# Kernel tuning notes

Hardware: AMD Instinct MI355X
Metric: run time of the kernel (lower is better)

The kernel has to match this reference:

```python
import jax, jax.numpy as jnp
from jax import lax


D_MODEL = 2048
BATCH = 32
SEQ = 256
DEPTH = 2
DEC_BATCH = 8
DEC_SEQ = 2048

GRID_W = 64
BRANCH = D_MODEL // 2
N_SLICES = 6
N_DIR = 2
N_EVEN = (DEPTH + 1) // 2
N_ODD = DEPTH // 2
LRU_HEADS = 8
LRU_HEAD_DIM = BRANCH // LRU_HEADS
LRU_CONV = 4
LRU_C = 8.0
RET_HEADS = 8
RET_HEAD_DIM = BRANCH // RET_HEADS
RET_CHUNK = 128
FOURIER_GROUPS = 4
SCONV = 3
ROPE_BASE = 10000.0
EPS = 1e-6


def rmsnorm(x, g):
    xf = x.astype(jnp.float32)
    y = xf * lax.rsqrt(jnp.mean(xf * xf, axis=-1, keepdims=True) + EPS)
    return (y * g.astype(jnp.float32)).astype(x.dtype)


def modulation(cond, ada_w, ada_b):
    m = jax.nn.silu(cond) @ ada_w + ada_b
    shift, scale, gate = jnp.split(m[:, None, :], 3, axis=-1)
    return shift, scale, gate


def dwconv(x, w, pad_lo, pad_hi):
    return lax.conv_general_dilated(
        x, w.astype(x.dtype)[:, None, :], window_strides=(1,), padding=[(pad_lo, pad_hi)],
        dimension_numbers=('NWC', 'WIO', 'NWC'), feature_group_count=x.shape[-1])


def grid_rope(n_tokens):
    rows = n_tokens // GRID_W
    row = jnp.repeat(jnp.arange(rows, dtype=jnp.float32), GRID_W)
    col = jnp.tile(jnp.arange(GRID_W, dtype=jnp.float32), rows)
    n_freq = RET_HEAD_DIM // 4
    freqs = ROPE_BASE ** (-jnp.arange(n_freq, dtype=jnp.float32) / n_freq)
    ang = jnp.concatenate([row[:, None] * freqs, col[:, None] * freqs], axis=-1)
    return jnp.cos(ang), jnp.sin(ang)


def apply_rope(x, cos, sin):
    x1, x2 = jnp.split(x, 2, axis=-1)
    cs, sn = cos[:, None, :], sin[:, None, :]
    return jnp.concatenate([x1 * cs - x2 * sn, x1 * sn + x2 * cs], axis=-1)


def linear_scan(a, b, h0):
    def comb(l, r):
        return l[0] * r[0], r[0] * l[1] + r[1]
    a_cum, h = lax.associative_scan(comb, (a, b), axis=1)
    return h + a_cum * h0[:, None, :]


def rglru_dir(u, h0, lam, w_r, b_r, w_i, b_i):
    bsz, t, w = u.shape
    uh = u.reshape(bsz, t, LRU_HEADS, LRU_HEAD_DIM)
    r = jax.nn.sigmoid(jnp.einsum('bthi,hij->bthj', uh, w_r).reshape(bsz, t, w) + b_r)
    i = jax.nn.sigmoid(jnp.einsum('bthi,hij->bthj', uh, w_i).reshape(bsz, t, w) + b_i)
    log_a = -LRU_C * r * jax.nn.softplus(-lam.astype(jnp.float32))
    a = jnp.exp(log_a)
    norm_in = jnp.sqrt(-jnp.expm1(2.0 * log_a))
    h = linear_scan(a, norm_in * (i * u), h0)
    return h, h[:, -1]


def lru_mixer(xa, h0s, conv_w, conv_b, lam, w_r, b_r, w_i, b_i):
    u = (dwconv(xa, conv_w, 2, 1) + conv_b).astype(jnp.float32)
    h0s = h0s.astype(jnp.float32)
    hf, sf = rglru_dir(u, h0s[:, 0], lam[0], w_r[0], b_r[0], w_i[0], b_i[0])
    hb, sb = rglru_dir(jnp.flip(u, 1), h0s[:, 1], lam[1], w_r[1], b_r[1], w_i[1], b_i[1])
    return hf + jnp.flip(hb, 1), jnp.stack([sf, sb], axis=1)


def retention_dir(q, k, v, s0, log_g):
    bsz, nh, t, d = q.shape
    n_chunks = t // RET_CHUNK
    idx = jnp.arange(RET_CHUNK, dtype=jnp.float32)
    diff = idx[:, None] - idx[None, :]
    mask = jnp.where(diff >= 0, jnp.exp(log_g[:, None, None] * jnp.maximum(diff, 0.0)), 0.0)
    q_dec = jnp.exp(log_g[:, None] * (idx + 1.0))[..., None]
    k_dec = jnp.exp(log_g[:, None] * (RET_CHUNK - 1.0 - idx))[..., None]
    chunk_dec = jnp.exp(log_g * RET_CHUNK)[:, None, None]

    def to_chunks(z):
        return z.reshape(bsz, nh, n_chunks, RET_CHUNK, d).transpose(2, 0, 1, 3, 4)

    def step(s, qkv):
        qi, ki, vi = qkv
        scores = jnp.einsum('bhid,bhjd->bhij', qi, ki) * mask
        o = jnp.einsum('bhij,bhje->bhie', scores, vi) + jnp.einsum('bhid,bhde->bhie', qi * q_dec, s)
        s = s * chunk_dec + jnp.einsum('bhjd,bhje->bhde', ki * k_dec, vi)
        return s, o

    s_fin, oc = lax.scan(step, s0, (to_chunks(q), to_chunks(k), to_chunks(v)))
    o = oc.transpose(1, 2, 0, 3, 4).reshape(bsz, nh, t, d)
    return o, s_fin


def retention_mixer(q, k, v, s0s, ret_decay, ret_norm_g, rope):
    bsz, t, w = q.shape
    shp = (bsz, t, RET_HEADS, RET_HEAD_DIM)
    qh = q.astype(jnp.float32).reshape(shp)
    kh = k.astype(jnp.float32).reshape(shp) * (RET_HEAD_DIM ** -0.5)
    vh = v.astype(jnp.float32).reshape(shp)
    if rope is not None:
        qh = apply_rope(qh, *rope)
        kh = apply_rope(kh, *rope)
    qh, kh, vh = (z.transpose(0, 2, 1, 3) for z in (qh, kh, vh))
    log_g = jax.nn.log_sigmoid(ret_decay.astype(jnp.float32))
    s0s = s0s.astype(jnp.float32)
    of, sf = retention_dir(qh, kh, vh, s0s[:, 0], log_g[0])
    ob, sb = retention_dir(jnp.flip(qh, 2), jnp.flip(kh, 2), jnp.flip(vh, 2), s0s[:, 1], log_g[1])
    o = (of + jnp.flip(ob, 2)).transpose(0, 2, 1, 3)
    o = o * lax.rsqrt(jnp.mean(o * o, axis=-1, keepdims=True) + EPS)
    o = o.reshape(bsz, t, w) * ret_norm_g.astype(jnp.float32)
    return o, jnp.stack([sf, sb], axis=1)


def fourier_mixer(u):
    bsz, t, w = u.shape
    ug = u.astype(jnp.float32).reshape(bsz, t, FOURIER_GROUPS, w // FOURIER_GROUPS)
    y = jnp.fft.fftn(ug, axes=(1, 3), norm='ortho').real
    return y.reshape(bsz, t, w)


def shortconv_mixer(gb, gc, xd, conv_w):
    return (gb * dwconv(gc * xd, conv_w, 1, 1)).astype(jnp.float32)


def layer_lru_retention(x, cond, h0_lru, s0_ret, rope, norm_g, ada_w, ada_b, w_in, w_out,
                        conv_w, conv_b, lam, w_r, b_r, w_i, b_i, ret_decay, ret_norm_g):
    shift, scale, gate = modulation(cond, ada_w, ada_b)
    h = rmsnorm(x, norm_g) * (1.0 + scale) + shift
    xa, ga, q, k, v, gb = jnp.split(h @ w_in, N_SLICES, axis=-1)
    ya, s_lru = lru_mixer(xa, h0_lru, conv_w, conv_b, lam, w_r, b_r, w_i, b_i)
    yb, s_ret = retention_mixer(q, k, v, s0_ret, ret_decay, ret_norm_g, rope)
    y = jnp.concatenate([ya * jax.nn.silu(ga.astype(jnp.float32)),
                         yb * jax.nn.silu(gb.astype(jnp.float32))], axis=-1).astype(x.dtype)
    return x + gate * (y @ w_out), s_lru, s_ret


def layer_fourier_shortconv(x, cond, norm_g, ada_w, ada_b, w_in, w_out, conv_w):
    shift, scale, gate = modulation(cond, ada_w, ada_b)
    h = rmsnorm(x, norm_g) * (1.0 + scale) + shift
    xc, gc, bd, cd, xd, gd = jnp.split(h @ w_in, N_SLICES, axis=-1)
    yc = fourier_mixer(xc)
    yd = shortconv_mixer(bd, cd, xd, conv_w)
    y = jnp.concatenate([yc * jax.nn.silu(gc.astype(jnp.float32)),
                         yd * jax.nn.silu(gd.astype(jnp.float32))], axis=-1).astype(x.dtype)
    return x + gate * (y @ w_out)


def setup_inputs(seed: int = 0) -> dict:
    key = jax.random.key(seed)
    ks = iter(jax.random.split(key, 32))
    f32 = jnp.float32

    def nrm(shape, s):
        return s * jax.random.normal(next(ks), shape, f32)

    W, D = BRANCH, D_MODEL
    x_prompt = nrm((BATCH, SEQ, D), 1.0)
    x_sample = nrm((DEC_BATCH, DEC_SEQ, D), 1.0)
    state_lru = nrm((DEC_BATCH, N_EVEN, N_DIR, W), 0.5)
    state_ret = nrm((DEC_BATCH, N_EVEN, N_DIR, RET_HEADS, RET_HEAD_DIM, RET_HEAD_DIM), 1.0)
    c = nrm((DEC_BATCH, D), 1.0)
    c_ctx = nrm((D,), 1.0)
    norm_g = 1.0 + nrm((DEPTH, D), 0.02)
    ada_w = nrm((DEPTH, D, 3 * D), 0.5 * D ** -0.5)
    ada_b = nrm((DEPTH, 3 * D), 0.01)
    w_in = nrm((DEPTH, D, N_SLICES * W), D ** -0.5)
    w_out = nrm((DEPTH, 2 * W, D), (2 * W) ** -0.5)
    lru_conv_w = nrm((N_EVEN, LRU_CONV, W), LRU_CONV ** -0.5)
    lru_conv_b = nrm((N_EVEN, W), 0.01)
    a_c = jax.random.uniform(next(ks), (N_EVEN, N_DIR, W), f32, 0.9, 0.999)
    a = a_c ** (1.0 / LRU_C)
    lru_lambda = jnp.log(a) - jnp.log1p(-a)
    lru_w_r = nrm((N_EVEN, N_DIR, LRU_HEADS, LRU_HEAD_DIM, LRU_HEAD_DIM), LRU_HEAD_DIM ** -0.5)
    lru_b_r = nrm((N_EVEN, N_DIR, W), 0.01)
    lru_w_i = nrm((N_EVEN, N_DIR, LRU_HEADS, LRU_HEAD_DIM, LRU_HEAD_DIM), LRU_HEAD_DIM ** -0.5)
    lru_b_i = nrm((N_EVEN, N_DIR, W), 0.01)
    expo = 5.0 + jnp.arange(RET_HEADS, dtype=f32)
    ret_decay = jnp.log(2.0 ** expo - 1.0) + nrm((N_EVEN, N_DIR, RET_HEADS), 0.1)
    ret_norm_g = 1.0 + nrm((N_EVEN, W), 0.02)
    sconv_w = nrm((N_ODD, SCONV, W), SCONV ** -0.5)
    final_norm_g = 1.0 + nrm((D,), 0.02)
    return {'x_prompt': x_prompt, 'x_sample': x_sample, 'state_lru': state_lru, 'state_ret': state_ret,
            'c': c, 'c_ctx': c_ctx, 'norm_g': norm_g, 'ada_w': ada_w, 'ada_b': ada_b,
            'w_in': w_in, 'w_out': w_out, 'lru_conv_w': lru_conv_w, 'lru_conv_b': lru_conv_b,
            'lru_lambda': lru_lambda, 'lru_w_r': lru_w_r, 'lru_b_r': lru_b_r, 'lru_w_i': lru_w_i,
            'lru_b_i': lru_b_i, 'ret_decay': ret_decay, 'ret_norm_g': ret_norm_g,
            'sconv_w': sconv_w, 'final_norm_g': final_norm_g}


def reference(x_prompt, x_sample, state_lru, state_ret, c, c_ctx, norm_g, ada_w, ada_b, w_in, w_out,
              lru_conv_w, lru_conv_b, lru_lambda, lru_w_r, lru_b_r, lru_w_i, lru_b_i,
              ret_decay, ret_norm_g, sconv_w, final_norm_g):
    rope = grid_rope(x_sample.shape[1])
    cond_ctx = c_ctx[None, :]
    b_ctx = x_prompt.shape[0]
    zero_lru = jnp.zeros((b_ctx, N_DIR, BRANCH), jnp.float32)
    zero_ret = jnp.zeros((b_ctx, N_DIR, RET_HEADS, RET_HEAD_DIM, RET_HEAD_DIM), jnp.float32)
    xp, xs = x_prompt, x_sample
    lru_states, ret_states = [], []
    for l in range(DEPTH):
        j = l // 2
        shared = (norm_g[l], ada_w[l], ada_b[l], w_in[l], w_out[l])
        if l % 2 == 0:
            mix = (lru_conv_w[j], lru_conv_b[j], lru_lambda[j], lru_w_r[j], lru_b_r[j],
                   lru_w_i[j], lru_b_i[j], ret_decay[j], ret_norm_g[j])
            xp, s_lru, s_ret = layer_lru_retention(xp, cond_ctx, zero_lru, zero_ret, None, *shared, *mix)
            xs, _, _ = layer_lru_retention(xs, c, state_lru[:, j], state_ret[:, j], rope, *shared, *mix)
            lru_states.append(s_lru)
            ret_states.append(s_ret)
        else:
            xp = layer_fourier_shortconv(xp, cond_ctx, *shared, sconv_w[j])
            xs = layer_fourier_shortconv(xs, c, *shared, sconv_w[j])
    y_prompt = rmsnorm(xp, final_norm_g)
    y_sample = rmsnorm(xs, final_norm_g)
    new_state_lru = jnp.stack(lru_states, axis=1).astype(x_prompt.dtype)
    new_state_ret = jnp.stack(ret_states, axis=1).astype(x_prompt.dtype)
    return (y_prompt, y_sample, new_state_lru, new_state_ret)
```

## Files before the change

### kernel.hip

```cpp
#include <hip/hip_runtime.h>
#include <hip/hip_cooperative_groups.h>
#include <cstdio>
namespace cg = cooperative_groups;

#ifndef MK_PER_PHASE_LAUNCH
#define MK_PER_PHASE_LAUNCH 0
#endif

#define LAS __attribute__((address_space(3)))
typedef unsigned short bf16_t;
typedef short bf16x8 __attribute__((ext_vector_type(8)));
typedef float f32x4 __attribute__((ext_vector_type(4)));
typedef float f32x2 __attribute__((ext_vector_type(2)));
typedef unsigned u32x4 __attribute__((ext_vector_type(4)));
typedef unsigned u32x2 __attribute__((ext_vector_type(2)));

constexpr int D = 2048, WB = 1024, NTOK = 24576, NPR = 8192;
constexpr int LDS_BYTES = 147456;
constexpr float EPSV = 1e-6f;
constexpr float LOG2E = 1.4426950408889634f;
constexpr size_t SLICE_ELEMS = (size_t)NTOK * WB;

constexpr size_t WS_CTL = 0;
constexpr size_t WS_MOD = 65536;
// ... 325 lines not shown
#pragma unroll
        for (int j = 0; j < 8; ++j) { const int col = 4 * lane + 256 * j; const f32x4 g = *(const f32x4*)(ng + col), s1 = *(const f32x4*)(sc + col), s0 = *(const f32x4*)(sh + col);
            const f32x4 hv = (v[j] * rstd * g) * (1.0f + s1) + s0;
            u32x2 o; o.x = pk2(hv[0], hv[1]); o.y = pk2(hv[2], hv[3]); *(u32x2*)(H + (size_t)row * D + col) = o; }
    }
}

__device__ __forceinline__ int ret_slot(int seq, int h, int dir, int ch) { return seq < 32 ? (((seq * 8 + h) * 2 + dir) * 2 + ch) : (1024 + ((((seq - 32) * 8 + h) * 2 + dir) * 16 + ch)); }
__device__ __forceinline__ void ret_chain(const Params& p, LAS unsigned char* lds, int seq, int h, int dir, int eh) {
    const int tid = threadIdx.x, lane = tid & 63, w = tid >> 6, q = lane >> 4, fr = lane & 15;
    LAS unsigned char* Kt = lds;
    LAS unsigned char* Vt = lds + 34816;
    const bool smp = seq >= 32; const int nch = smp ? 16 : 2; const int rb = smp ? NPR + (seq - 32) * 2048 : seq * 256;
    const bf16_t* Pk = (const bf16_t*)(p.ws + WS_P) + 3 * SLICE_ELEMS; const bf16_t* Pv = (const bf16_t*)(p.ws + WS_P) + 4 * SLICE_ELEMS;
    bf16_t* Sbuf = (bf16_t*)(p.ws + WS_H);
    const float* ropeC = (const float*)(p.ws + WS_ROPE); const float* ropeS = ropeC + 2048 * 64;
    const float lg2 = -log1pf(expf(-p.ret_decay[dir * 8 + h])) * LOG2E;
    const float cd = exp2f(lg2 * 128.0f);
    f32x4 acc[4];
    if (smp) { const float* S0 = p.state_ret + (size_t)(((seq - 32) * 2 + dir) * 8 + h) * 16384;
#pragma unroll
        for (int nb = 0; nb < 4; ++nb)
#pragma unroll
            for (int r = 0; r < 4; ++r) acc[nb][r] = S0[(16 * w + 4 * q + r) * 128 + 64 * eh + 16 * nb + fr]; }
    else {
#pragma unroll
        for (int nb = 0; nb < 4; ++nb) acc[nb] = (f32x4){0.f, 0.f, 0.f, 0.f}; }
    for (int step = 0; step < nch; ++step) {
        const int ch = dir ? nch - 1 - step : step;
        { bf16_t* Sd = Sbuf + (size_t)ret_slot(seq, h, dir, ch) * 16384;
#pragma unroll
          for (int nb = 0; nb < 4; ++nb) { u32x2 v; v.x = pk2(acc[nb][0], acc[nb][1]); v.y = pk2(acc[nb][2], acc[nb][3]);
              *(u32x2*)(Sd + (64 * eh + 16 * nb + fr) * 128 + 16 * w + 4 * q) = v; } }
        { const int tp = tid & 63, fg = tid >> 6, f0 = fg * 8; float o1[2][8], o2[2][8];
#pragma unroll
          for (int tk = 0; tk < 2; ++tk) { const int tl = 2 * tp + tk; const size_t row = (size_t)(rb + ch * 128 + tl);
              const u32x4 a = *(const u32x4*)(Pk + row * 1024 + h * 128 + f0), b = *(const u32x4*)(Pk + row * 1024 + h * 128 + 64 + f0);
              const float x1[8] = {bflo(a.x), bfhi(a.x), bflo(a.y), bfhi(a.y), bflo(a.z), bfhi(a.z), bflo(a.w), bfhi(a.w)};
              const float x2[8] = {bflo(b.x), bfhi(b.x), bflo(b.y), bfhi(b.y), bflo(b.z), bfhi(b.z), bflo(b.w), bfhi(b.w)};
              const float dec = exp2f(lg2 * (float)(dir ? tl : 127 - tl)) * 0.08838834764831845f;
              if (smp) { const int t = ch * 128 + tl; const f32x4 c0 = *(const f32x4*)(ropeC + t * 64 + f0), c1 = *(const f32x4*)(ropeC + t * 64 + f0 + 4), s0 = *(const f32x4*)(ropeS + t * 64 + f0), s1 = *(const f32x4*)(ropeS + t * 64 + f0 + 4);
#pragma unroll
                  for (int j = 0; j < 8; ++j) { const float cs = j < 4 ? c0[j & 3] : c1[j & 3], sn = j < 4 ? s0[j & 3] : s1[j & 3]; o1[tk][j] = (x1[j] * cs - x2[j] * sn) * dec; o2[tk][j] = (x1[j] * sn + x2[j] * cs) * dec; } }
              else {
#pragma unroll
                  for (int j = 0; j < 8; ++j) { o1[tk][j] = x1[j] * dec; o2[tk][j] = x2[j] * dec; } } }
#pragma unroll
          for (int j = 0; j < 8; ++j) { *(LAS unsigned*)(Kt + (f0 + j) * 272 + tp * 4) = pk2(o1[0][j], o1[1][j]); *(LAS unsigned*)(Kt + (64 + f0 + j) * 272 + tp * 4) = pk2(o2[0][j], o2[1][j]); }
          const size_t row0 = (size_t)(rb + ch * 128 + 2 * tp);
          const u32x4 va = *(const u32x4*)(Pv + row0 * 1024 + h * 128 + 64 * eh + f0), vb = *(const u32x4*)(Pv + (row0 + 1) * 1024 + h * 128 + 64 * eh + f0);
          const unsigned wa[4] = {va.x, va.y, va.z, va.w}, wb[4] = {vb.x, vb.y, vb.z, vb.w};
#pragma unroll
          for (int j = 0; j < 4; ++j) { *(LAS unsigned*)(Vt + (f0 + 2 * j) * 272 + tp * 4) = (wa[j] & 0xffffu) | (wb[j] << 16); *(LAS unsigned*)(Vt + (f0 + 2 * j + 1) * 272 + tp * 4) = (wa[j] >> 16) | (wb[j] & 0xffff0000u); } }
        __syncthreads();
#pragma unroll
        for (int nb = 0; nb < 4; ++nb) acc[nb] = acc[nb] * cd;
#pragma unroll
        for (int ks = 0; ks < 4; ++ks) { const bf16x8 A = *(const LAS bf16x8*)(Kt + (16 * w + fr) * 272 + (32 * ks + 8 * q) * 2);
#pragma unroll
            for (int nb = 0; nb < 4; ++nb) { const bf16x8 B = *(const LAS bf16x8*)(Vt + (16 * nb + fr) * 272 + (32 * ks + 8 * q) * 2); acc[nb] = __builtin_amdgcn_mfma_f32_16x16x32_bf16(A, B, acc[nb], 0, 0, 0); } }
        __syncthreads();
    }
    if (!smp) { float* So = p.out + OUT_SRET + (size_t)((seq * 2 + dir) * 8 + h) * 16384;
#pragma unroll
        for (int nb = 0; nb < 4; ++nb)
#pragma unroll
            for (int r = 0; r < 4; ++r) So[(16 * w + 4 * q + r) * 128 + 64 * eh + 16 * nb + fr] = acc[nb][r]; }
}

__device__ __forceinline__ void ret_out_unit(const Params& p, LAS unsigned char* lds, int gch, int h) {
    const int tid = threadIdx.x, lane = tid & 63, w = tid >> 6, q = lane >> 4, fr = lane & 15;
    LAS unsigned char* Qs = lds; LAS unsigned char* Ks = lds + 34816; LAS unsigned char* Vt = lds + 2 * 34816; LAS unsigned char* Pw = lds + 3 * 34816 + w * 4352;
    const bool smp = gch >= 64; const int seq = smp ? 32 + ((gch - 64) >> 4) : (gch >> 1); const int ch = smp ? ((gch - 64) & 15) : (gch & 1);
    const size_t row0 = (size_t)gch * 128;
    const bf16_t* Pq = (const bf16_t*)(p.ws + WS_P) + 2 * SLICE_ELEMS; const bf16_t* Pk = Pq + SLICE_ELEMS; const bf16_t* Pv = Pk + SLICE_ELEMS; bf16_t* Pg = (bf16_t*)(p.ws + WS_P) + 5 * SLICE_ELEMS;
    const bf16_t* Sbuf = (const bf16_t*)(p.ws + WS_H);
    const float* ropeC = (const float*)(p.ws + WS_ROPE); const float* ropeS = ropeC + 2048 * 64;
    const float lgf = -log1pf(expf(-p.ret_decay[h])) * LOG2E, lgb = -log1pf(expf(-p.ret_decay[8 + h])) * LOG2E;
#pragma unroll
    for (int rep = 0; rep < 2; ++rep) { const int it = tid + 512 * rep, fg = it & 7, tl = it >> 3, f0 = fg * 8; const size_t row = row0 + tl;
#pragma unroll
        for (int which = 0; which < 2; ++which) { const bf16_t* src = which ? Pk : Pq; LAS unsigned char* dst = which ? Ks : Qs; const float scl = which ? 0.08838834764831845f : 1.0f;
            const u32x4 a = *(const u32x4*)(src + row * 1024 + h * 128 + f0), b = *(const u32x4*)(src + row * 1024 + h * 128 + 64 + f0);
            const float x1[8] = {bflo(a.x), bfhi(a.x), bflo(a.y), bfhi(a.y), bflo(a.z), bfhi(a.z), bflo(a.w), bfhi(a.w)};
            const float x2[8] = {bflo(b.x), bfhi(b.x), bflo(b.y), bfhi(b.y), bflo(b.z), bfhi(b.z), bflo(b.w), bfhi(b.w)};
            float o1[8], o2[8];
            if (smp) { const int t = ch * 128 + tl; const f32x4 c0 = *(const f32x4*)(ropeC + t * 64 + f0), c1 = *(const f32x4*)(ropeC + t * 64 + f0 + 4), s0 = *(const f32x4*)(ropeS + t * 64 + f0), s1 = *(const f32x4*)(ropeS + t * 64 + f0 + 4);
#pragma unroll
                for (int j = 0; j < 8; ++j) { const float cs = j < 4 ? c0[j & 3] : c1[j & 3], sn = j < 4 ? s0[j & 3] : s1[j & 3]; o1[j] = (x1[j] * cs - x2[j] * sn) * scl; o2[j] = (x1[j] * sn + x2[j] * cs) * scl; } }
            else {
#pragma unroll
                for (int j = 0; j < 8; ++j) { o1[j] = x1[j] * scl; o2[j] = x2[j] * scl; } }
            u32x4 w1, w2; w1.x = pk2(o1[0], o1[1]); w1.y = pk2(o1[2], o1[3]); w1.z = pk2(o1[4], o1[5]); w1.w = pk2(o1[6], o1[7]);
            w2.x = pk2(o2[0], o2[1]); w2.y = pk2(o2[2], o2[3]); w2.z = pk2(o2[4], o2[5]); w2.w = pk2(o2[6], o2[7]);
            *(LAS u32x4*)(dst + tl * 272 + f0 * 2) = w1; *(LAS u32x4*)(dst + tl * 272 + (64 + f0) * 2) = w2; } }
#pragma unroll
    for (int rep = 0; rep < 2; ++rep) { const int it = tid + 512 * rep, tp = it & 63, eg = it >> 6, e0 = eg * 8; const size_t row = row0 + 2 * tp;
        const u32x4 va = *(const u32x4*)(Pv + row * 1024 + h * 128 + e0), vb = *(const u32x4*)(Pv + (row + 1) * 1024 + h * 128 + e0);
        const unsigned wa[4] = {va.x, va.y, va.z, va.w}, wb[4] = {vb.x, vb.y, vb.z, vb.w};
#pragma unroll
        for (int j = 0; j < 4; ++j) { *(LAS unsigned*)(Vt + (e0 + 2 * j) * 272 + tp * 4) = (wa[j] & 0xffffu) | (wb[j] << 16); *(LAS unsigned*)(Vt + (e0 + 2 * j + 1) * 272 + tp * 4) = (wa[j] >> 16) | (wb[j] & 0xffff0000u); } }
    __syncthreads();
    bf16x8 aQ[4];
#pragma unroll
    for (int ks = 0; ks < 4; ++ks) aQ[ks] = *(const LAS bf16x8*)(Qs + (16 * w + fr) * 272 + (32 * ks + 8 * q) * 2);
#pragma unroll
    for (int nb = 0; nb < 8; ++nb) { f32x4 s = (f32x4){0.f, 0.f, 0.f, 0.f};
#pragma unroll
        for (int ks = 0; ks < 4; ++ks) { const bf16x8 B = *(const LAS bf16x8*)(Ks + (16 * nb + fr) * 272 + (32 * ks + 8 * q) * 2); s = __builtin_amdgcn_mfma_f32_16x16x32_bf16(aQ[ks], B, s, 0, 0, 0); }
#pragma unroll
        for (int r = 0; r < 4; ++r) { const int dlt = (16 * w + 4 * q + r) - (16 * nb + fr);
            const float m = dlt > 0 ? exp2f(lgf * (float)dlt) : (dlt < 0 ? exp2f(lgb * (float)(-dlt)) : 2.0f);
            *(LAS bf16_t*)(Pw + (4 * q + r) * 272 + (16 * nb + fr) * 2) = f2bf(s[r] * m); } }
    LDS_FENCE(); __builtin_amdgcn_wave_barrier();
    f32x4 o[8];
#pragma unroll
    for (int eb = 0; eb < 8; ++eb) o[eb] = (f32x4){0.f, 0.f, 0.f, 0.f};
#pragma unroll
    for (int ks = 0; ks < 4; ++ks) { const bf16x8 A = *(const LAS bf16x8*)(Pw + fr * 272 + (32 * ks + 8 * q) * 2);
#pragma unroll
        for (int eb = 0; eb < 8; ++eb) { const bf16x8 B = *(const LAS bf16x8*)(Vt + (16 * eb + fr) * 272 + (32 * ks + 8 * q) * 2); o[eb] = __builtin_amdgcn_mfma_f32_16x16x32_bf16(A, B, o[eb], 0, 0, 0); } }
#pragma unroll
    for (int dir = 0; dir < 2; ++dir) { const bf16_t* Sd = Sbuf + (size_t)ret_slot(seq, h, dir, ch) * 16384; const float lg = dir ? lgb : lgf;
        float dec[4];
#pragma unroll
        for (int r = 0; r < 4; ++r) { const int tl = 16 * w + 4 * q + r; dec[r] = exp2f(lg * (float)(dir ? 128 - tl : tl + 1)); }
#pragma unroll
        for (int eb = 0; eb < 8; ++eb) { f32x4 s = (f32x4){0.f, 0.f, 0.f, 0.f};
#pragma unroll
            for (int ks = 0; ks < 4; ++ks) { const bf16x8 B = *(const bf16x8*)(Sd + (16 * eb + fr) * 128 + 32 * ks + 8 * q); s = __builtin_amdgcn_mfma_f32_16x16x32_bf16(aQ[ks], B, s, 0, 0, 0); }
#pragma unroll
            for (int r = 0; r < 4; ++r) o[eb][r] += dec[r] * s[r]; } }
    float rstd[4];
#pragma unroll
    for (int r = 0; r < 4; ++r) { float ss = 0.f;
#pragma unroll
        for (int eb = 0; eb < 8; ++eb) ss += o[eb][r] * o[eb][r];
        ss += __shfl_xor(ss, 1); ss += __shfl_xor(ss, 2); ss += __shfl_xor(ss, 4); ss += __shfl_xor(ss, 8);
        rstd[r] = 1.0f / sqrtf(ss * (1.0f / 128.0f) + EPSV); }
    LDS_FENCE(); __builtin_amdgcn_wave_barrier();
#pragma unroll
    for (int eb = 0; eb < 8; ++eb) { const int e = 16 * eb + fr; const float g = p.ret_norm_g[h * 128 + e];
#pragma unroll
        for (int r = 0; r < 4; ++r) { const size_t row = row0 + 16 * w + 4 * q + r; const float gt = bflo((unsigned)Pg[row * 1024 + h * 128 + e]);
            *(LAS bf16_t*)(Pw + (4 * q + r) * 272 + e * 2) = f2bf(o[eb][r] * rstd[r] * g * silu(gt)); } }
    LDS_FENCE(); __builtin_amdgcn_wave_barrier();
#pragma unroll
    for (int it = 0; it < 4; ++it) { const int rr = q + 4 * it; const u32x4 v = *(const LAS u32x4*)(Pw + rr * 272 + fr * 16);
        *(u32x4*)(Pg + (row0 + 16 * w + rr) * 1024 + h * 128 + fr * 8) = v; }
    __syncthreads();
}

template <bool FWD>
__device__ __forceinline__ void tile_scan(float (&a)[4][4], float (&b)[4][4], int q, int lane, float& Atot, float& Btot) {
    float As[4], Bs[4], At[4], Bt[4], Ae[4], Be[4];
#pragma unroll
    for (int mb = 0; mb < 4; ++mb) {
        if (FWD) { float A = a[mb][0], B = b[mb][0];
#pragma unroll
            for (int r = 1; r < 4; ++r) { B = B * a[mb][r] + b[mb][r]; A *= a[mb][r]; } As[mb] = A; Bs[mb] = B; }
        else { float A = a[mb][3], B = b[mb][3];
#pragma unroll
            for (int r = 2; r >= 0; --r) { B = B * a[mb][r] + b[mb][r]; A *= a[mb][r]; } As[mb] = A; Bs[mb] = B; }
    }
    const int n1 = FWD ? lane - 16 : lane + 16, n2 = FWD ? lane - 32 : lane + 32;
    const bool v1 = FWD ? (q >= 1) : (q <= 2), v2 = FWD ? (q >= 2) : (q <= 1);
#pragma unroll
    for (int mb = 0; mb < 4; ++mb) {
        const float A1 = __shfl(As[mb], n1), B1 = __shfl(Bs[mb], n1);
        if (v1) { Bs[mb] = B1 * As[mb] + Bs[mb]; As[mb] = A1 * As[mb]; }
        const float A2 = __shfl(As[mb], n2), B2 = __shfl(Bs[mb], n2);
        if (v2) { Bs[mb] = B2 * As[mb] + Bs[mb]; As[mb] = A2 * As[mb]; }
    }
    const int ntot = FWD ? (lane & 15) + 48 : (lane & 15);
#pragma unroll
    for (int mb = 0; mb < 4; ++mb) { At[mb] = __shfl(As[mb], ntot); Bt[mb] = __shfl(Bs[mb], ntot);
        const float ae = __shfl(As[mb], n1), be = __shfl(Bs[mb], n1); Ae[mb] = v1 ? ae : 1.0f; Be[mb] = v1 ? be : 0.0f; }
    float Ac = 1.0f, Bc = 0.0f;
#pragma unroll
    for (int i = 0; i < 4; ++i) { const int mb = FWD ? i : 3 - i;
        float cum = Ac * Ae[mb], hh = Bc * Ae[mb] + Be[mb];
#pragma unroll
        for (int j = 0; j < 4; ++j) { const int r = FWD ? j : 3 - j; hh = a[mb][r] * hh + b[mb][r]; cum = cum * a[mb][r]; b[mb][r] = hh; a[mb][r] = cum; }
        Bc = Bc * At[mb] + Bt[mb]; Ac = Ac * At[mb]; }
    Atot = Ac; Btot = Bc;
}
__device__ __forceinline__ void lru_pass1_unit(const Params& p, LAS unsigned char* lds, int gt, int h) {
    const int tid = threadIdx.x, lane = tid & 63, w = tid >> 6, q = lane >> 4, fr = lane & 15;
    LAS float* Uf = (LAS float*)lds;
    LAS unsigned char* Ub = lds + 33792;
    LAS unsigned char* Ot = lds + 33792 + 17408;
    const bf16_t* xa = (const bf16_t*)(p.ws + WS_P);
    const int T = gt < 128 ? 256 : 2048, t0 = gt < 128 ? (gt & 3) * 64 : ((gt - 128) & 31) * 64; const size_t row0 = (size_t)gt * 64;
    { const int c2 = tid & 63, tg = tid >> 6, hc = h * 128 + 2 * c2;
      const f32x2 w0 = *(const f32x2*)(p.lru_conv_w + hc), w1 = *(const f32x2*)(p.lru_conv_w + 1024 + hc), w2 = *(const f32x2*)(p.lru_conv_w + 2048 + hc), w3 = *(const f32x2*)(p.lru_conv_w + 3072 + hc), bb = *(const f32x2*)(p.lru_conv_b + hc);
      float x0[11], x1[11];
#pragma unroll
      for (int i = 0; i < 11; ++i) { const int tl = tg * 8 - 2 + i, tt = t0 + tl; unsigned v = 0u; if (tt >= 0 && tt < T) v = *(const unsigned*)(xa + (size_t)((long)row0 + tl) * 1024 + hc); x0[i] = bflo(v); x1[i] = bfhi(v); }
#pragma unroll
      for (int j = 0; j < 8; ++j) { const float u0 = w0[0] * x0[j] + w1[0] * x0[j + 1] + w2[0] * x0[j + 2] + w3[0] * x0[j + 3] + bb[0];
          const float u1 = w0[1] * x1[j] + w1[1] * x1[j + 1] + w2[1] * x1[j + 2] + w3[1] * x1[j + 3] + bb[1]; const int tl = tg * 8 + j;
          *(LAS f32x2*)(Uf + tl * 132 + 2 * c2) = (f32x2){u0, u1}; *(LAS unsigned*)(Ub + tl * 272 + 4 * c2) = pk2(u0, u1); } }
    __syncthreads();
    float ga[4][4][4];
    { bf16x8 aU[4][4];
#pragma unroll
      for (int mb = 0; mb < 4; ++mb)
#pragma unroll
          for (int ks = 0; ks < 4; ++ks) aU[mb][ks] = *(const LAS bf16x8*)(Ub + (16 * mb + fr) * 272 + (32 * ks + 8 * q) * 2);
      const bf16_t* Wg = (const bf16_t*)(p.ws + WS_WG) + (size_t)h * 512 * 128;
#pragma unroll
      for (int g = 0; g < 4; ++g) { bf16x8 bW[4];
#pragma unroll
          for (int ks = 0; ks < 4; ++ks) bW[ks] = *(const bf16x8*)(Wg + (size_t)(g * 128 + 16 * w + fr) * 128 + 32 * ks + 8 * q);
#pragma unroll
          for (int mb = 0; mb < 4; ++mb) { f32x4 s = (f32x4){0.f, 0.f, 0.f, 0.f};
#pragma unroll
              for (int ks = 0; ks < 4; ++ks) s = __builtin_amdgcn_mfma_f32_16x16x32_bf16(aU[mb][ks], bW[ks], s, 0, 0, 0);
              ga[g][mb][0] = s[0]; ga[g][mb][1] = s[1]; ga[g][mb][2] = s[2]; ga[g][mb][3] = s[3]; } } }
    const int hc = h * 128 + 16 * w + fr;
    const float kf = -8.0f * LOG2E * log1pf(expf(-p.lru_lambda[hc])), kb = -8.0f * LOG2E * log1pf(expf(-p.lru_lambda[1024 + hc]));
    const float brf = p.lru_b_r[hc], bif = p.lru_b_i[hc], brb = p.lru_b_r[1024 + hc], bib = p.lru_b_i[1024 + hc];
#pragma unroll
    for (int mb = 0; mb < 4; ++mb)
#pragma unroll
        for (int r = 0; r < 4; ++r) { const float uu = Uf[(16 * mb + 4 * q + r) * 132 + 16 * w + fr];
            const float af = exp2f(kf * sigm(ga[0][mb][r] + brf)), bf_ = sqrtf(fmaxf(1.0f - af * af, 0.0f)) * sigm(ga[1][mb][r] + bif) * uu;
            const float ab = exp2f(kb * sigm(ga[2][mb][r] + brb)), bb_ = sqrtf(fmaxf(1.0f - ab * ab, 0.0f)) * sigm(ga[3][mb][r] + bib) * uu;
            ga[0][mb][r] = af; ga[1][mb][r] = bf_; ga[2][mb][r] = ab; ga[3][mb][r] = bb_; }
    float Af, Bf, Ab, Bb;
    tile_scan<true>(ga[0], ga[1], q, lane, Af, Bf);
    tile_scan<false>(ga[2], ga[3], q, lane, Ab, Bb);
#pragma unroll
    for (int mb = 0; mb < 4; ++mb)
#pragma unroll
        for (int r = 0; r < 4; ++r) { const int off = (16 * mb + 4 * q + r) * 272 + (16 * w + fr) * 2;
            *(LAS bf16_t*)(Ot + off) = f2bf(ga[1][mb][r] + ga[3][mb][r]); *(LAS bf16_t*)(Ot + 17408 + off) = f2bf(ga[0][mb][r]); *(LAS bf16_t*)(Ot + 2 * 17408 + off) = f2bf(ga[2][mb][r]); }
    if (q == 0) { float* carr = (float*)(p.ws + WS_CARR);
        *(f32x2*)(carr + ((size_t)(gt * 2 + 0) * 1024 + hc) * 2) = (f32x2){Af, Bf}; *(f32x2*)(carr + ((size_t)(gt * 2 + 1) * 1024 + hc) * 2) = (f32x2){Ab, Bb}; }
    __syncthreads();
    bf16_t* L = (bf16_t*)p.out;
#pragma unroll
    for (int k = 0; k < 6; ++k) { const int idx = tid + 512 * k, tile = idx >> 10, rem = idx & 1023, row = rem >> 4, chk = rem & 15;
        const u32x4 v = *(const LAS u32x4*)(Ot + tile * 17408 + row * 272 + chk * 16);
        *(u32x4*)(L + (size_t)tile * SLICE_ELEMS + (row0 + row) * 1024 + h * 128 + chk * 8) = v; }
    __syncthreads();
}
__device__ __forceinline__ void lru_pass2_unit(const Params& p, int gt, int half) {
    const int tid = threadIdx.x, c4 = half * 512 + (tid & 127) * 4, rg = tid >> 7;
    const bool prm = gt < 128; const int seq = prm ? (gt >> 2) : 32 + ((gt - 128) >> 5); const int ti = prm ? (gt & 3) : ((gt - 128) & 31); const int nT = prm ? 4 : 32; const int gt0 = gt - ti;
    const float* carr = (const float*)(p.ws + WS_CARR);
    f32x4 hf = (f32x4){0.f, 0.f, 0.f, 0.f}, hb = hf;
    if (!prm) { hf = *(const f32x4*)(p.state_lru + (size_t)((seq - 32) * 2 + 0) * 1024 + c4); hb = *(const f32x4*)(p.state_lru + (size_t)((seq - 32) * 2 + 1) * 1024 + c4); }
    for (int k = 0; k < ti; ++k) { const float* cp = carr + ((size_t)((gt0 + k) * 2 + 0) * 1024 + c4) * 2; const f32x4 c0 = *(const f32x4*)cp, c1 = *(const f32x4*)(cp + 4);
        hf[0] = c0[0] * hf[0] + c0[1]; hf[1] = c0[2] * hf[1] + c0[3]; hf[2] = c1[0] * hf[2] + c1[1]; hf[3] = c1[2] * hf[3] + c1[3]; }
    for (int k = nT - 1; k > ti; --k) { const float* cp = carr + ((size_t)((gt0 + k) * 2 + 1) * 1024 + c4) * 2; const f32x4 c0 = *(const f32x4*)cp, c1 = *(const f32x4*)(cp + 4);
        hb[0] = c0[0] * hb[0] + c0[1]; hb[1] = c0[2] * hb[1] + c0[3]; hb[2] = c1[0] * hb[2] + c1[1]; hb[3] = c1[2] * hb[3] + c1[3]; }
    if (prm && rg == 0) {
        if (ti == nT - 1) { const float* cp = carr + ((size_t)(gt * 2 + 0) * 1024 + c4) * 2; const f32x4 c0 = *(const f32x4*)cp, c1 = *(const f32x4*)(cp + 4);
            *(f32x4*)(p.out + OUT_SLRU + (size_t)(seq * 2 + 0) * 1024 + c4) = (f32x4){c0[0] * hf[0] + c0[1], c0[2] * hf[1] + c0[3], c1[0] * hf[2] + c1[1], c1[2] * hf[3] + c1[3]}; }
        if (ti == 0) { const float* cp = carr + ((size_t)(gt * 2 + 1) * 1024 + c4) * 2; const f32x4 c0 = *(const f32x4*)cp, c1 = *(const f32x4*)(cp + 4);
            *(f32x4*)(p.out + OUT_SLRU + (size_t)(seq * 2 + 1) * 1024 + c4) = (f32x4){c0[0] * hb[0] + c0[1], c0[2] * hb[1] + c0[3], c1[0] * hb[2] + c1[1], c1[2] * hb[3] + c1[3]}; }
    }
    const bf16_t* L = (const bf16_t*)p.out; bf16_t* Pga = (bf16_t*)(p.ws + WS_P) + SLICE_ELEMS;
#pragma unroll 4
    for (int i = 0; i < 16; ++i) { const size_t off = ((size_t)gt * 64 + rg * 16 + i) * 1024 + c4;
        const u32x2 s = *(const u32x2*)(L + off), af = *(const u32x2*)(L + SLICE_ELEMS + off), ab = *(const u32x2*)(L + 2 * SLICE_ELEMS + off), g = *(const u32x2*)(Pga + off);
        const float y0 = (bflo(s.x) + bflo(af.x) * hf[0] + bflo(ab.x) * hb[0]) * silu(bflo(g.x)), y1 = (bfhi(s.x) + bfhi(af.x) * hf[1] + bfhi(ab.x) * hb[1]) * silu(bfhi(g.x));
        const float y2 = (bflo(s.y) + bflo(af.y) * hf[2] + bflo(ab.y) * hb[2]) * silu(bflo(g.y)), y3 = (bfhi(s.y) + bfhi(af.y) * hf[3] + bfhi(ab.y) * hb[3]) * silu(bfhi(g.y));
        u32x2 o; o.x = pk2(y0, y1); o.y = pk2(y2, y3); *(u32x2*)(Pga + off) = o; }
}

__device__ __forceinline__ void sconv_unit(const Params& p, int gt, int half) {
    const int tid = threadIdx.x, c4 = half * 512 + (tid & 127) * 4, rg = tid >> 7;
    const int T = gt < 128 ? 256 : 2048, t0 = (gt < 128 ? (gt & 3) : ((gt - 128) & 31)) * 64;
    const bf16_t* P = (const bf16_t*)(p.ws + WS_P); const bf16_t* Pb = P + 2 * SLICE_ELEMS; const bf16_t* Pc = P + 3 * SLICE_ELEMS; const bf16_t* Px = P + 4 * SLICE_ELEMS; bf16_t* Pg = (bf16_t*)(p.ws + WS_P) + 5 * SLICE_ELEMS;
    const f32x4 w0 = *(const f32x4*)(p.sconv_w + c4), w1 = *(const f32x4*)(p.sconv_w + 1024 + c4), w2 = *(const f32x4*)(p.sconv_w + 2048 + c4);
    const int tl0 = rg * 16;
    f32x4 vprev, vcur, vnext;
    auto loadv = [&](int tl) -> f32x4 { const int tt = t0 + tl; if (tt < 0 || tt >= T) return (f32x4){0.f, 0.f, 0.f, 0.f};
        const size_t off = (size_t)((long)gt * 64 + tl) * 1024 + c4; const u32x2 c = *(const u32x2*)(Pc + off), x = *(const u32x2*)(Px + off);
        return (f32x4){bflo(c.x) * bflo(x.x), bfhi(c.x) * bfhi(x.x), bflo(c.y) * bflo(x.y), bfhi(c.y) * bfhi(x.y)}; };
    vprev = loadv(tl0 - 1); vcur = loadv(tl0);
#pragma unroll 4
    for (int i = 0; i < 16; ++i) { const int tl = tl0 + i; vnext = loadv(tl + 1);
        const size_t off = ((size_t)gt * 64 + tl) * 1024 + c4; const u32x2 b = *(const u32x2*)(Pb + off), g = *(const u32x2*)(Pg + off);
        const f32x4 cv = w0 * vprev + w1 * vcur + w2 * vnext;
        u32x2 o; o.x = pk2(bflo(b.x) * cv[0] * silu(bflo(g.x)), bfhi(b.x) * cv[1] * silu(bfhi(g.x))); o.y = pk2(bflo(b.y) * cv[2] * silu(bflo(g.y)), bfhi(b.y) * cv[3] * silu(bfhi(g.y)));
        *(u32x2*)(Pg + off) = o; vprev = vcur; vcur = vnext; }
}

__device__ __forceinline__ void final_norm_phase(const Params& p) {
    const int tid = threadIdx.x, lane = tid & 63, wave = tid >> 6;
    for (int row = blockIdx.x * 8 + wave; row < NTOK; row += gridDim.x * 8) {
        float* xr = p.out + (size_t)row * D; f32x4 v[8]; float ss = 0.f;
#pragma unroll
        for (int j = 0; j < 8; ++j) { v[j] = *(const f32x4*)(xr + 4 * lane + 256 * j); ss += (v[j][0] * v[j][0] + v[j][1] * v[j][1]) + (v[j][2] * v[j][2] + v[j][3] * v[j][3]); }
        const float rstd = 1.0f / sqrtf(wave_sum(ss) * (1.0f / 2048.0f) + EPSV);
#pragma unroll
        for (int j = 0; j < 8; ++j) { const int col = 4 * lane + 256 * j; const f32x4 g = *(const f32x4*)(p.final_norm_g + col); *(f32x4*)(xr + col) = v[j] * rstd * g; }
    }
}

constexpr int NPH = 12;
__global__ void __launch_bounds__(512, 2) mk_fwd(Params p) {
    extern __shared__ __attribute__((aligned(16))) unsigned char lds_raw[];
    LAS unsigned char* lds = (LAS unsigned char*)lds_raw;
    const int G = gridDim.x, bid = blockIdx.x;
#define IN(k) (p.ph_lo <= (k) && (k) < p.ph_hi)
#define SEAM(k) do { if (IN(k) && IN((k) + 1)) { cg::this_grid().sync(); } } while (0)
    const char* Hb = (const char*)(p.ws + WS_H);
    bf16_t* Pb = (bf16_t*)(p.ws + WS_P);
    const float* mod = (const float*)(p.ws + WS_MOD);

    if (IN(0)) ph0_prep(p, lds);
    SEAM(0);
    if (IN(1)) normmod_phase(p, p.x_prompt, p.x_sample - (size_t)NPR * D, 0);
    SEAM(1);
    if (IN(2)) { pg8::GCfg g{2048, 2048, 32, 1 << 30, 0l}; pg8::SchedInProj S{Hb, (const char*)(p.ws + WS_WIN), G, bid}; pg8::EpiBf16Store E{Pb, 1024};
        pg8::gemm_phase(lds, g, S, E); }
    SEAM(2);
    if (IN(3)) {
        for (int ci = bid; ci < 1280; ci += G) {
            if (ci < 256) { const int eh = ci & 1, dir = (ci >> 1) & 1, h = (ci >> 2) & 7, b = ci >> 5; ret_chain(p, lds, 32 + b, h, dir, eh); }
            else { const int cj = ci - 256; const int eh = cj & 1, dir = (cj >> 1) & 1, h = (cj >> 2) & 7, b = cj >> 5; ret_chain(p, lds, b, h, dir, eh); } }
        for (int u = bid; u < 3072; u += G) lru_pass1_unit(p, lds, u >> 3, u & 7);
    }
    SEAM(3);
    if (IN(4)) {
        for (int u = bid; u < 1536; u += G) ret_out_unit(p, lds, u >> 3, u & 7);
        for (int u = bid; u < 768; u += G) lru_pass2_unit(p, u >> 1, u & 1);
    }
    SEAM(4);
    if (IN(5)) { pg8::GCfg g{1024, 2048, 32, 16, (long)(4 * SLICE_ELEMS * 2) - 2048l}; pg8::SchedOutProj S{(const char*)(Pb + SLICE_ELEMS), (const char*)(p.ws + WS_WOUT), G, bid};
        pg8::EpiResid E{p.x_prompt, p.x_sample - (size_t)NPR * D, p.out, mod + 4096};
        pg8::gemm_phase(lds, g, S, E); }
    SEAM(5);
    if (IN(6)) normmod_phase(p, p.out, p.out, 1);
    SEAM(6);
    if (IN(7)) { pg8::GCfg g{2048, 2048, 32, 1 << 30, 0l}; pg8::SchedInProj S{Hb, (const char*)(p.ws + WS_WIN) + (size_t)6144 * 2048 * 2, G, bid}; pg8::EpiBf16Store E{Pb, 1024};
        pg8::gemm_phase(lds, g, S, E); }
    SEAM(7);
    if (IN(8)) {
        bf16_t* PQT = (bf16_t*)(p.ws + WS_H);
        { pg8::GCfg g{256, 1024, 4, 1 << 30, 0l}; pg8::SchedF1 S{(const char*)(p.ws + WS_TAB1), (const char*)(Pb + (size_t)NPR * 1024), G, bid, 2048, 8, (long)32 * 1024 * 512}; pg8::EpiBf16Store E{PQT, 4096};
          pg8::gemm_phase(lds, g, S, E); }
        { pg8::GCfg g{256, 1024, 4, 1 << 30, 0l}; pg8::SchedF1 S{(const char*)(p.ws + WS_TAB1), (const char*)Pb, G, bid, 256, 32, 0l}; pg8::EpiBf16Store E{PQT, 512};
          pg8::gemm_phase(lds, g, S, E); }
        for (int u = bid; u < 768; u += G) sconv_unit(p, u >> 1, u & 1);
    }
    SEAM(8);
    if (IN(9)) {
        const char* PQT = (const char*)(p.ws + WS_H);
        { pg8::GCfg g{4096, 4096, 64, 1 << 30, 0l}; pg8::SchedF2 S{(const char*)(p.ws + WS_TAB2S), PQT + (size_t)32 * 1024 * 512 * 2, G, bid, 2048, 8, NPR}; pg8::EpiSiluInPlace E{Pb};
          pg8::gemm_phase(lds, g, S, E); }
        { pg8::GCfg g{512, 512, 8, 1 << 30, 0l}; pg8::SchedF2 S{(const char*)(p.ws + WS_TAB2P), PQT, G, bid, 256, 32, 0}; pg8::EpiSiluInPlace E{Pb};
          pg8::gemm_phase(lds, g, S, E); }
    }
    SEAM(9);
    if (IN(10)) { pg8::GCfg g{1024, 2048, 32, 16, (long)(4 * SLICE_ELEMS * 2) - 2048l}; pg8::SchedOutProj S{(const char*)(Pb + SLICE_ELEMS), (const char*)(p.ws + WS_WOUT) + (size_t)2048 * 2048 * 2, G, bid};
        pg8::EpiResid E{p.out, p.out, p.out, mod + 9 * 6144 + 4096};
        pg8::gemm_phase(lds, g, S, E); }
    SEAM(10);
    if (IN(11)) final_norm_phase(p);
#undef IN
#undef SEAM
}

extern "C" void kernel_launch(void* const* d_in, const int* in_sizes, int n_in, void* d_out, int out_size, void* d_ws, size_t ws_size, hipStream_t stream) {
    static int grid = 0;
    if (grid == 0) {
        int dev = 0, cus = 0, per_cu = 0;
        if (n_in != 22 || ws_size < WS_END) { fprintf(stderr, "kernel_launch: unexpected n_in %d / ws_size %zu (need %zu)\n", n_in, ws_size, (size_t)WS_END); grid = -1; return; }
        hipGetDevice(&dev); hipDeviceGetAttribute(&cus, hipDeviceAttributeMultiprocessorCount, dev);
        if (hipFuncSetAttribute((const void*)mk_fwd, hipFuncAttributeMaxDynamicSharedMemorySize, LDS_BYTES) != hipSuccess) { fprintf(stderr, "kernel_launch: hipFuncSetAttribute failed\n"); grid = -1; return; }
        if (hipOccupancyMaxActiveBlocksPerMultiprocessor(&per_cu, (const void*)mk_fwd, 512, LDS_BYTES) != hipSuccess || per_cu < 1) { fprintf(stderr, "kernel_launch: occupancy query says %d blocks per CU\n", per_cu); (void)hipGetLastError(); per_cu = 1; }
        grid = cus;
        (void)per_cu;
    }
    if (grid < 0) return;
    Params p{};
    const float** pp = (const float**)&p;
    for (int i = 0; i < 22; ++i) pp[i] = (const float*)d_in[i];
    p.out = (float*)d_out; p.ws = (unsigned char*)d_ws;
#if MK_PER_PHASE_LAUNCH
    for (int ph = 0; ph < NPH; ++ph) { p.ph_lo = ph; p.ph_hi = ph + 1; hipLaunchKernelGGL(mk_fwd, dim3(grid), dim3(512), LDS_BYTES, stream, p); }
#else
    p.ph_lo = 0; p.ph_hi = NPH;
    void* args[] = {&p};
    hipError_t e = hipLaunchCooperativeKernel((const void*)mk_fwd, dim3(grid), dim3(512), args, LDS_BYTES, stream);
    if (e != hipSuccess) fprintf(stderr, "kernel_launch: cooperative launch failed: %s (grid %d)\n", hipGetErrorString(e), grid);
#endif
}
```

Measured before the change: 2.957 ms.

## Replace cooperative grid syncs with hierarchical per-XCD atomic barrier

Swaps cg::this_grid().sync() at every phase seam after the first for a custom two-level barrier. Blocks first count arrivals within their XCD, then one leader per XCD joins a global counter, and release/acquire fences are placed around the generation bumps. This targets the cost of the cross-XCD grid barrier, which is paid about ten times per launch. In exchange it adds a memset of the control area before each launch, spin loops with a timeout escape, and relies on getreg XCC IDs and first-seam arrival counting being correct.

```diff
diff --git a/kernel.hip b/kernel.hip
--- a/kernel.hip
+++ b/kernel.hip
@@ -651,13 +651,79 @@
     }
 }
 
+
+#define XB_TMO      128
+#define XB_XCNT(j)  (256  + 64 * (j))
+#define XB_XSUB(j)  (1280 + 64 * (j))
+#define XB_XGEN(j)  (2304 + 64 * (j))
+#define XB_TOP      3328
+#define XB_TOPGEN   3392
+#define XCD_BAR_WORDS 3456
+#define XB_SPIN_CAP (1u << 18)
+__device__ __forceinline__ unsigned xb_ld(unsigned* p)              { return __hip_atomic_load(p, __ATOMIC_RELAXED, __HIP_MEMORY_SCOPE_AGENT); }
+__device__ __forceinline__ unsigned xb_add(unsigned* p, unsigned v) { return __hip_atomic_fetch_add(p, v, __ATOMIC_RELAXED, __HIP_MEMORY_SCOPE_AGENT); }
+__device__ __forceinline__ unsigned xb_xcc_id() { return (unsigned)__builtin_amdgcn_s_getreg((3 << 11) | 20) & 0xFu; }
+#define XB_SPIN(cond, bar) do { unsigned _sp = 0; while (cond) { __builtin_amdgcn_s_sleep(1); \
+    if ((++_sp & 255u) == 0u) { if (xb_ld(&(bar)[XB_TMO])) break; if (_sp > XB_SPIN_CAP) { atomicAdd(&(bar)[XB_TMO], 1u); break; } } } } while (0)
+struct XcdBarrier { unsigned* bar; unsigned x; volatile LAS unsigned* st; };
+__device__ __forceinline__ XcdBarrier xcd_barrier_post(unsigned* bar, volatile LAS unsigned* st) {
+    XcdBarrier b; b.bar = bar; b.x = xb_xcc_id(); b.st = st;
+    if (threadIdx.x == 0) (void)xb_add(&bar[XB_XCNT(b.x)], 1u);
+    return b;
+}
+__device__ __forceinline__ void xcd_barrier_complete(unsigned* bar, unsigned x, unsigned& nloc, unsigned& nx) {
+    const unsigned G = gridDim.x * gridDim.y * gridDim.z;
+    unsigned sum, cnt, mine, sp = 0u;
+    for (;;) {
+        sum = 0u; cnt = 0u; mine = 0u;
+#pragma unroll
+        for (unsigned j = 0; j < 16; ++j) { const unsigned c = xb_ld(&bar[XB_XCNT(j)]); sum += c; cnt += (c > 0u) ? 1u : 0u; mine = (j == x) ? c : mine; }
+        if (sum == G) break;
+        __builtin_amdgcn_s_sleep(1);
+        if ((++sp & 255u) == 0u) { if (xb_ld(&bar[XB_TMO])) break; if (sp > XB_SPIN_CAP) { atomicAdd(&bar[XB_TMO], 1u); break; } }
+    }
+    nloc = mine > 0u ? mine : 1u; nx = cnt > 0u ? cnt : 1u;
+}
+__device__ __forceinline__ void xcd_barrier(const XcdBarrier& b) {
+    asm volatile("s_waitcnt vmcnt(0)" ::: "memory");
+    __syncthreads();
+    if (threadIdx.x == 0) {
+        unsigned* bar = b.bar;
+        __builtin_amdgcn_s_waitcnt(0);
+        unsigned nloc = b.st[0], nx = b.st[1];
+        if (nloc == 0u) { xcd_barrier_complete(bar, b.x, nloc, nx); b.st[0] = nloc; b.st[1] = nx; }
+        const unsigned old = xb_add(&bar[XB_XSUB(b.x)], 1u);
+        const unsigned gen = old / nloc;
+        if (old + 1u == (gen + 1u) * nloc) {
+            __builtin_amdgcn_fence(__ATOMIC_RELEASE, "agent");
+            asm volatile("s_waitcnt vmcnt(0)" ::: "memory");
+            const unsigned og = xb_add(&bar[XB_TOP], 1u);
+            const unsigned tg = og / nx;
+            if (og + 1u == (tg + 1u) * nx) xb_add(&bar[XB_TOPGEN], 1u);
+            else XB_SPIN(xb_ld(&bar[XB_TOPGEN]) == tg, bar);
+            __builtin_amdgcn_fence(__ATOMIC_ACQUIRE, "agent");
+            xb_add(&bar[XB_XGEN(b.x)], 1u);
+            asm volatile("s_waitcnt vmcnt(0)" ::: "memory");
+        } else {
+            XB_SPIN(xb_ld(&bar[XB_XGEN(b.x)]) == gen, bar);
+            __builtin_amdgcn_fence(__ATOMIC_ACQUIRE, "agent");
+            asm volatile("s_waitcnt vmcnt(0)" ::: "memory");
+        }
+    }
+    __syncthreads();
+}
+
 constexpr int NPH = 12;
 __global__ void __launch_bounds__(512, 2) mk_fwd(Params p) {
     extern __shared__ __attribute__((aligned(16))) unsigned char lds_raw[];
     LAS unsigned char* lds = (LAS unsigned char*)lds_raw;
     const int G = gridDim.x, bid = blockIdx.x;
 #define IN(k) (p.ph_lo <= (k) && (k) < p.ph_hi)
-#define SEAM(k) do { if (IN(k) && IN((k) + 1)) { cg::this_grid().sync(); } } while (0)
+    volatile LAS unsigned* MISC = (volatile LAS unsigned*)(lds + LDS_BYTES - 16);
+    if (threadIdx.x < 4) MISC[threadIdx.x] = 0u;
+    __syncthreads();
+    const XcdBarrier xbar = xcd_barrier_post((unsigned*)(p.ws + WS_CTL), MISC);
+#define SEAM(k) do { if (IN(k) && IN((k) + 1)) { if ((k) == 0) cg::this_grid().sync(); else xcd_barrier(xbar); } } while (0)
     const char* Hb = (const char*)(p.ws + WS_H);
     bf16_t* Pb = (bf16_t*)(p.ws + WS_P);
     const float* mod = (const float*)(p.ws + WS_MOD);
@@ -721,7 +787,7 @@
     if (grid == 0) {
         int dev = 0, cus = 0, per_cu = 0;
         if (n_in != 22 || ws_size < WS_END) { fprintf(stderr, "kernel_launch: unexpected n_in %d / ws_size %zu (need %zu)\n", n_in, ws_size, (size_t)WS_END); grid = -1; return; }
-        hipGetDevice(&dev); hipDeviceGetAttribute(&cus, hipDeviceAttributeMultiprocessorCount, dev);
+        (void)hipGetDevice(&dev); (void)hipDeviceGetAttribute(&cus, hipDeviceAttributeMultiprocessorCount, dev);
         if (hipFuncSetAttribute((const void*)mk_fwd, hipFuncAttributeMaxDynamicSharedMemorySize, LDS_BYTES) != hipSuccess) { fprintf(stderr, "kernel_launch: hipFuncSetAttribute failed\n"); grid = -1; return; }
         if (hipOccupancyMaxActiveBlocksPerMultiprocessor(&per_cu, (const void*)mk_fwd, 512, LDS_BYTES) != hipSuccess || per_cu < 1) { fprintf(stderr, "kernel_launch: occupancy query says %d blocks per CU\n", per_cu); (void)hipGetLastError(); per_cu = 1; }
         grid = cus;
@@ -732,6 +798,7 @@
     const float** pp = (const float**)&p;
     for (int i = 0; i < 22; ++i) pp[i] = (const float*)d_in[i];
     p.out = (float*)d_out; p.ws = (unsigned char*)d_ws;
+    if (hipMemsetAsync((char*)d_ws + WS_CTL, 0, 65536, stream) != hipSuccess) { fprintf(stderr, "kernel_launch: hipMemsetAsync failed\n"); return; }
 #if MK_PER_PHASE_LAUNCH
     for (int ph = 0; ph < NPH; ++ph) { p.ph_lo = ph; p.ph_hi = ph + 1; hipLaunchKernelGGL(mk_fwd, dim3(grid), dim3(512), LDS_BYTES, stream, p); }
 #else
```

After: 2.730 ms. -7.7%, faster.
